# Kernel optimization log

Hardware: AMD Instinct MI355X
Metric: run time of the kernel (lower is better)

## Reference

```python
import math
import jax, jax.numpy as jnp
from jax import lax
import numpy as np

D_MODEL = 1024
BATCH = 16
SEQ = 256
DEPTH = 4
DEC_BATCH = 2
DEC_SEQ = 1024
PAST_LEN = 512

GRID_W = 64
D_MIX = D_MODEL
H_A = 4
DA = 64
H_B = 4
DB = 64
NA_ROWS = 8
NA_COLS = 16
NA_QCB = 16
NA_KCB = NA_QCB + NA_COLS
H_C = 4
DC = 64
CHUNK = 64
D_FF = 4 * D_MODEL
QBLK = 128
ROPE_BASE = 10000.0
EPS = 1e-5
ALPHA = (2 * DEPTH) ** 0.25
BETA = (8 * DEPTH) ** -0.25
A_QK = H_A * 2 * DA
A_V = H_A * 2 * DA
B_W = H_B * DB
C_W = H_C * DC
C_GATES = 4 * H_C
IN_SIZES = (A_QK, A_QK, A_V, B_W, B_W, B_W, C_W, C_W, C_W, C_W, C_GATES)
N_IN = A_QK * 2 + A_V + 3 * B_W + 4 * C_W + C_GATES


def layer_norm(x, g, b):
    xf = x.astype(jnp.float32)
    mu = jnp.mean(xf, -1, keepdims=True)
    var = jnp.mean(jnp.square(xf - mu), -1, keepdims=True)
    return ((xf - mu) * lax.rsqrt(var + EPS) * g.astype(jnp.float32) + b.astype(jnp.float32)).astype(x.dtype)


def head_rms(x, g):
    xf = x.astype(jnp.float32)
    return xf * lax.rsqrt(jnp.mean(xf * xf, -1, keepdims=True) + EPS) * g.astype(jnp.float32)


def merge_heads(x):
    b, h, n, d = x.shape
    return x.transpose(0, 2, 1, 3).reshape(b, n, h * d)


def split_proj(p, gate_bias):
    b, n, _ = p.shape
    offs = np.cumsum(IN_SIZES)[:-1].tolist()
    aq, ak, av, bq, bk, bv, cq, ck, cv, co, cg = jnp.split(p, offs, axis=-1)
    two = lambda t: t.reshape(b, n, H_A, 2, DA).transpose(0, 2, 1, 3, 4)
    heads = lambda t, h: t.reshape(b, n, h, -1).transpose(0, 2, 1, 3)
    gates = (cg + gate_bias).astype(jnp.float32).reshape(b, n, 4, H_C).transpose(0, 2, 3, 1)
    return (two(aq), two(ak), heads(av, H_A), heads(bq, H_B), heads(bk, H_B), heads(bv, H_B),
            heads(cq, H_C), heads(ck, H_C), heads(cv, H_C), heads(co, H_C), gates)


def map_query_blocks(fn, q):
    b, h, nq = q.shape[:3]
    nb = nq // QBLK
    qb = jnp.moveaxis(q.reshape(b, h, nb, QBLK, *q.shape[3:]), 2, 0)
    out = lax.map(fn, qb)
    return jnp.moveaxis(out, 0, 2).reshape(b, h, nq, -1)


def rope_1d(x, cos, sin):
    half = x.shape[-1] // 2
    x1, x2 = x[..., :half], x[..., half:]
    return jnp.concatenate([x1 * cos - x2 * sin, x1 * sin + x2 * cos], axis=-1)


def axial_rope(x):
    n = x.shape[2]
    dh = DA // 2
    nf = dh // 2
    freqs = ROPE_BASE ** (-jnp.arange(nf, dtype=jnp.float32) / nf)
    t = jnp.arange(n)
    row = (t // GRID_W).astype(jnp.float32)
    col = (t % GRID_W).astype(jnp.float32)
    ar = (row[:, None] * freqs).reshape(n, 1, nf)
    ac = (col[:, None] * freqs).reshape(n, 1, nf)
    xf = x.astype(jnp.float32)
    out = jnp.concatenate([rope_1d(xf[..., :dh], jnp.cos(ar), jnp.sin(ar)),
                           rope_1d(xf[..., dh:], jnp.cos(ac), jnp.sin(ac))], axis=-1)
    return out.astype(x.dtype)


def diff_lambda_value(lp, lam_init):
    lp = lp.astype(jnp.float32)
    return jnp.exp(jnp.sum(lp[0] * lp[1])) - jnp.exp(jnp.sum(lp[2] * lp[3])) + lam_init


def diff_attention(q, k, v, lam, g, lam_init):
    scale = DA ** -0.5

    def block(qb):
        s = jnp.einsum('bhqmd,bhkmd->bhmqk', qb, k).astype(jnp.float32) * scale
        p = jax.nn.softmax(s, axis=-1)
        a = p[:, :, 0] - lam * p[:, :, 1]
        return jnp.einsum('bhqk,bhkv->bhqv', a.astype(v.dtype), v)

    o = map_query_blocks(block, q)
    return (head_rms(o, g) * (1.0 - lam_init)).astype(v.dtype)


def dense_attention(q, k, v):
    scale = q.shape[-1] ** -0.5

    def block(qb):
        s = jnp.einsum('bhqd,bhkd->bhqk', qb, k).astype(jnp.float32) * scale
        p = jax.nn.softmax(s, axis=-1)
        return jnp.einsum('bhqk,bhkd->bhqd', p.astype(v.dtype), v)

    return map_query_blocks(block, q)


def neighbourhood_attention(q, k, v, ctx_k, ctx_v, rpb):
    b, h, n, d = q.shape
    rows = n // GRID_W
    kh = min(NA_ROWS, rows)
    ncb = GRID_W // NA_QCB
    r = jnp.arange(rows)
    key_rows = jnp.clip(r - kh // 2, 0, rows - kh)[:, None] + jnp.arange(kh)[None, :]
    qcol = jnp.arange(GRID_W).reshape(ncb, NA_QCB)
    win_start = jnp.clip(qcol - NA_COLS // 2, 0, GRID_W - NA_COLS)
    blk_start = jnp.clip(jnp.arange(ncb) * NA_QCB - NA_COLS // 2, 0, GRID_W - NA_KCB)
    key_cols = blk_start[:, None] + jnp.arange(NA_KCB)[None, :]
    kc = key_cols[:, None, :]
    valid = (kc >= win_start[..., None]) & (kc < win_start[..., None] + NA_COLS)
    dr = key_rows - r[:, None] + NA_ROWS - 1
    dc = kc - qcol[..., None] + NA_COLS - 1
    bias = jnp.take(jnp.take(rpb, dr, axis=1, mode='clip'), dc, axis=3, mode='clip').astype(jnp.float32)
    bias = jnp.where(valid, bias, -jnp.inf).transpose(0, 1, 3, 4, 2, 5)
    qg = q.reshape(b, h, rows, ncb, NA_QCB, d)
    gather = lambda t: jnp.take(jnp.take(t.reshape(b, h, rows, GRID_W, d), key_rows, axis=2), key_cols, axis=4)
    kg = gather(k)
    vg = gather(v)
    scale = d ** -0.5
    s_loc = jnp.einsum('bhrjcd,bhrijkd->bhrjcik', qg, kg).astype(jnp.float32) * scale + bias[None]
    nloc = kh * NA_KCB
    s_loc = s_loc.reshape(b, h, rows, ncb, NA_QCB, nloc)
    s_ctx = jnp.einsum('bhrjcd,bhld->bhrjcl', qg, ctx_k).astype(jnp.float32) * scale
    p = jax.nn.softmax(jnp.concatenate([s_loc, s_ctx], axis=-1), axis=-1).astype(v.dtype)
    p_loc = p[..., :nloc].reshape(b, h, rows, ncb, NA_QCB, kh, NA_KCB)
    o = (jnp.einsum('bhrjcik,bhrijkd->bhrjcd', p_loc, vg)
         + jnp.einsum('bhrjcl,bhld->bhrjcd', p[..., nloc:], ctx_v))
    return o.reshape(b, h, n, d)


def mlstm_chunked(q, k, v, ig, lf, c0, n0, m0):
    b, h, n, _ = q.shape
    nc = n // CHUNK
    chunks = lambda t: jnp.moveaxis(t.reshape(b, h, nc, CHUNK, *t.shape[3:]), 2, 0)
    tri = jnp.tril(jnp.ones((CHUNK, CHUNK), bool))

    def step(carry, xs):
        cm, nm, m = carry
        qc, kc, vc, ic, fc = xs
        bcum = jnp.cumsum(fc, axis=-1)
        dmat = jnp.where(tri, bcum[..., :, None] - bcum[..., None, :] + ic[..., None, :], -jnp.inf)
        inter = bcum + m[..., None]
        m_t = jnp.maximum(inter, jnp.max(dmat, -1))
        s = jnp.einsum('bhtd,bhsd->bhts', qc, kc) * jnp.exp(dmat - m_t[..., None])
        e = jnp.exp(inter - m_t)
        num = e[..., None] * jnp.einsum('bhtd,bhdv->bhtv', qc, cm) + jnp.einsum('bhts,bhsv->bhtv', s, vc)
        den = e * jnp.einsum('bhtd,bhd->bht', qc, nm) + jnp.sum(s, -1)
        hout = num / jnp.maximum(jnp.abs(den), jnp.exp(-m_t))[..., None]
        b_tot = bcum[..., -1]
        g = b_tot[..., None] - bcum + ic
        m_new = jnp.maximum(b_tot + m, jnp.max(g, -1))
        decay = jnp.exp(b_tot + m - m_new)
        wk = jnp.exp(g - m_new[..., None])
        c_new = decay[..., None, None] * cm + jnp.einsum('bhs,bhsd,bhsv->bhdv', wk, kc, vc)
        n_new = decay[..., None] * nm + jnp.einsum('bhs,bhsd->bhd', wk, kc)
        return (c_new, n_new, m_new), hout

    (cf, nf, mf), hs = lax.scan(step, (c0, n0, m0), tuple(chunks(t) for t in (q, k, v, ig, lf)))
    return jnp.moveaxis(hs, 0, 2).reshape(b, h, n, -1), cf, nf, mf


def mlstm_mix(q, k, v, o, gates, g, c0, n0, m0):
    f32 = jnp.float32
    qf = q.astype(f32) * DC ** -0.5
    kf, vf = k.astype(f32), v.astype(f32)
    c0, n0, m0 = c0.astype(f32), n0.astype(f32), m0.astype(f32)
    i_fw, f_fw, i_bw, f_bw = gates[:, 0], gates[:, 1], gates[:, 2], gates[:, 3]
    h_f, cf, nf, mf = mlstm_chunked(qf, kf, vf, i_fw, jax.nn.log_sigmoid(f_fw), c0[:, 0], n0[:, 0], m0[:, 0])
    flip = lambda t: jnp.flip(t, axis=2)
    h_b, cb, nb, mb = mlstm_chunked(flip(qf), flip(kf), flip(vf), flip(i_bw), flip(jax.nn.log_sigmoid(f_bw)),
                                    c0[:, 1], n0[:, 1], m0[:, 1])
    hsum = h_f + flip(h_b)
    out = head_rms(hsum, g[:, None, :]) * jax.nn.sigmoid(o.astype(f32))
    return (out.astype(q.dtype), jnp.stack([cf, cb], 1), jnp.stack([nf, nb], 1), jnp.stack([mf, mb], 1))


def adaln(cond, w, b):
    return jnp.split(jax.nn.silu(cond) @ w + b, 6, axis=-1)


def channel_mix(x, shift, scale, gate, w1, w2, g, b):
    hmod = x * (1 + scale) + shift
    y = jnp.square(jax.nn.relu(hmod @ w1)) @ w2
    return layer_norm(ALPHA * x + gate * y, g, b)


def context_mix(h, wi, gb, lam, lam_init, dg, mg):
    b, l, _ = h.shape
    aq, ak, av, bq, bk, bv, cq, ck, cv, co, gates = split_proj(h @ wi, gb)
    oa = diff_attention(aq, ak, av, lam, dg, lam_init)
    ob = dense_attention(bq, bk, bv)
    zc = jnp.zeros((b, 2, H_C, DC, DC), jnp.float32)
    zn = jnp.zeros((b, 2, H_C, DC), jnp.float32)
    zm = jnp.zeros((b, 2, H_C), jnp.float32)
    oc, sc, sn, sm = mlstm_mix(cq, ck, cv, co, gates, mg, zc, zn, zm)
    mix = jnp.concatenate([merge_heads(oa), merge_heads(ob), merge_heads(oc)], -1).astype(h.dtype)
    return mix, ak.reshape(b, H_A, l, 2 * DA), av, bk, bv, sc, sn, sm


def latent_mix(h, wi, gb, lam, lam_init, dg, mg, rpb, ca_k, ca_v, cb_k, cb_v, s_c, s_n, s_m):
    b = h.shape[0]
    aq, ak, av, bq, bk, bv, cq, ck, cv, co, gates = split_proj(h @ wi, gb)
    lc = ca_k.shape[2]
    ka = jnp.concatenate([ca_k.reshape(b, H_A, lc, 2, DA).astype(ak.dtype), axial_rope(ak)], axis=2)
    va = jnp.concatenate([ca_v.astype(av.dtype), av], axis=2)
    oa = diff_attention(axial_rope(aq), ka, va, lam, dg, lam_init)
    ob = neighbourhood_attention(bq, bk, bv, cb_k.astype(bk.dtype), cb_v.astype(bv.dtype), rpb)
    oc, _, _, _ = mlstm_mix(cq, ck, cv, co, gates, mg, s_c, s_n, s_m)
    return jnp.concatenate([merge_heads(oa), merge_heads(ob), merge_heads(oc)], -1).astype(h.dtype)


def setup_inputs(seed: int = 0) -> dict:
# ... rest of the reference not shown
```

## Files before the change

kernel.hip:

```cpp
#include <hip/hip_runtime.h>
#include <hip/hip_cooperative_groups.h>
#include <cstdio>
namespace cg = cooperative_groups;

#ifndef IM
#define IM 0xffff
#endif
#ifndef IM
#define IM 0xffff
#endif
#ifndef DUPM
#define DUPM 0
#endif
#ifndef PHM
#define PHM 0xffff
#endif
#ifndef SINGLE_LAUNCH
#define SINGLE_LAUNCH 1
#endif

#define LAS __attribute__((address_space(3)))
typedef unsigned short bf16_t;
typedef __attribute__((ext_vector_type(8))) short bf16x8;
typedef __attribute__((ext_vector_type(4))) short bf16x4;
// ... 53 lines not shown
#define VTID ((int)(threadIdx.x & 255))
constexpr int HALF_LDS = 73728;
constexpr int LDS_BYTES = 2 * HALF_LDS;
DI int opaque_v(int x) { asm volatile("" : "+v"(x)); return x; }
DI int opaque_s(int x) { x = __builtin_amdgcn_readfirstlane(x); asm volatile("" : "+s"(x)); return x; }
DI size_t opaque_zero() { size_t z = 0; asm volatile("" : "+s"(z)); return z; }
DI unsigned char* opaque_ws(unsigned char* w) { return w + opaque_zero(); }
DI float* opaque_out(float* w) { return w + opaque_zero(); }
DI unsigned short f2bf(float x) { unsigned u = __float_as_uint(x); u += 0x7fffu + ((u >> 16) & 1u); return (unsigned short)(u >> 16); }
DI float bf2f(unsigned short h) { return __uint_as_float(((unsigned)h) << 16); }
DI unsigned pack2(float a, float b) { return (unsigned)f2bf(a) | ((unsigned)f2bf(b) << 16); }
DI f32x4 mfma16(bf16x8 a, bf16x8 b, f32x4 c) { return __builtin_amdgcn_mfma_f32_16x16x32_bf16(a, b, c, 0, 0, 0); }
DI float fexp2(float x) { return __builtin_amdgcn_exp2f(x); }
DI bf16x8 pack8(float a0, float a1, float a2, float a3, float a4, float a5, float a6, float a7) {
    uint4 u;
    asm volatile("s_nop 1\n\tv_cvt_pk_bf16_f32 %0, %4, %5\n\tv_cvt_pk_bf16_f32 %1, %6, %7\n\tv_cvt_pk_bf16_f32 %2, %8, %9\n\tv_cvt_pk_bf16_f32 %3, %10, %11\n\ts_nop 1"
                 : "=&v"(u.x), "=&v"(u.y), "=&v"(u.z), "=&v"(u.w)
                 : "v"(a0), "v"(a1), "v"(a2), "v"(a3), "v"(a4), "v"(a5), "v"(a6), "v"(a7));
    return __builtin_bit_cast(bf16x8, u);
}
DI bf16x8 cat4(bf16x4 a, bf16x4 b) { return __builtin_shufflevector(a, b, 0, 1, 2, 3, 4, 5, 6, 7); }
DI float wave_sum(float v) {
#pragma unroll
    for (int o = 32; o > 0; o >>= 1) v += __shfl_xor(v, o);
    return v;
}
DI float grp_sum(float v) { v += __shfl_xor(v, 16); v += __shfl_xor(v, 32); return v; }
DI float grp_max(float v) { v = fmaxf(v, __shfl_xor(v, 16)); v = fmaxf(v, __shfl_xor(v, 32)); return v; }

DI void transpose_job(const float* __restrict__ src, bf16_t* __restrict__ dst, int R, int C, int Cpad, int nmat, float* tile, bool blocked = false) {
    const int tid = VTID;
    const int rt = R >> 6, ct = Cpad >> 6, per = rt * ct, total = per * nmat;
    for (int it = VBID; it < total; it += VGRID) {
        const int mat = it / per, rem = it - mat * per;
        const int r0 = (rem / ct) << 6, c0 = (rem % ct) << 6;
        const float* s = src + (size_t)mat * R * C;
        bf16_t* d = dst + (size_t)mat * Cpad * R;
#pragma unroll
        for (int i = 0; i < 4; ++i) {
            const int r = (tid >> 4) + 16 * i, c = (tid & 15) * 4;
            float4 v = make_float4(0.f, 0.f, 0.f, 0.f);
            if (c0 + c < C) v = *(const float4*)(s + (size_t)(r0 + r) * C + c0 + c);
            tile[r * 65 + c + 0] = v.x; tile[r * 65 + c + 1] = v.y; tile[r * 65 + c + 2] = v.z; tile[r * 65 + c + 3] = v.w;
        }
        __syncthreads();
        {
            const int c = tid >> 2, rs = (tid & 3) * 16;
            uint4 o0, o1;
            o0.x = pack2(tile[(rs + 0) * 65 + c], tile[(rs + 1) * 65 + c]);
            o0.y = pack2(tile[(rs + 2) * 65 + c], tile[(rs + 3) * 65 + c]);
            o0.z = pack2(tile[(rs + 4) * 65 + c], tile[(rs + 5) * 65 + c]);
            o0.w = pack2(tile[(rs + 6) * 65 + c], tile[(rs + 7) * 65 + c]);
            o1.x = pack2(tile[(rs + 8) * 65 + c], tile[(rs + 9) * 65 + c]);
            o1.y = pack2(tile[(rs + 10) * 65 + c], tile[(rs + 11) * 65 + c]);
            o1.z = pack2(tile[(rs + 12) * 65 + c], tile[(rs + 13) * 65 + c]);
            o1.w = pack2(tile[(rs + 14) * 65 + c], tile[(rs + 15) * 65 + c]);
            uint4* dp = blocked ? (uint4*)(d + ((size_t)((r0 + rs) >> 5) * Cpad + (c0 + c)) * 32 + ((r0 + rs) & 31))
                                : (uint4*)(d + (size_t)(c0 + c) * R + r0 + rs);
            dp[0] = o0; dp[1] = o1;
        }
        __syncthreads();
    }
}

DI void convert_job(const float* __restrict__ src, bf16_t* __restrict__ dst, size_t n) {
    for (size_t i = ((size_t)VBID * 256 + VTID) * 8; i < n; i += (size_t)VGRID * 256 * 8) {
        const float4 a = *(const float4*)(src + i), b = *(const float4*)(src + i + 4);
        uint4 o; o.x = pack2(a.x, a.y); o.y = pack2(a.z, a.w); o.z = pack2(b.x, b.y); o.w = pack2(b.z, b.w);
        *(uint4*)(dst + i) = o;
    }
}

DI void prep0(const Params& pin, unsigned char* smem) {
    const Params& p = pin; unsigned char* const ws_ = opaque_ws(pin.ws); float* const out_ = opaque_out(pin.out); const int tid = opaque_v(VTID);
    {
        float* sl = (float*)smem; float* red = (float*)(smem + 12288);
        for (int i = tid; i < 3072; i += 256) {
            const int cnd = i >> 10, k = i & 1023;
            const float v = (cnd == 0) ? p.c_ctx[k] : p.c[(cnd - 1) * 1024 + k];
            sl[i] = v / (1.f + __expf(-v));
        }
        __syncthreads();
        float* mod = (float*)(ws_ + OFF_MOD);
        const int kg = tid >> 4, cl = tid & 15;
        for (int it = VBID; it < 384; it += VGRID) {
            const int l = it / 96, j0 = (it % 96) * 64;
            const float* w = p.ada_w + (size_t)l * 1024 * 6144 + j0 + cl * 4;
            float4 a0 = make_float4(0, 0, 0, 0), a1 = a0, a2 = a0;
#pragma unroll 8
            for (int kk = 0; kk < 64; ++kk) {
                const int k = kg * 64 + kk;
                const float4 wv = *(const float4*)(w + (size_t)k * 6144);
                const float s0 = sl[k], s1 = sl[1024 + k], s2 = sl[2048 + k];
                a0.x += s0 * wv.x; a0.y += s0 * wv.y; a0.z += s0 * wv.z; a0.w += s0 * wv.w;
                a1.x += s1 * wv.x; a1.y += s1 * wv.y; a1.z += s1 * wv.z; a1.w += s1 * wv.w;
                a2.x += s2 * wv.x; a2.y += s2 * wv.y; a2.z += s2 * wv.z; a2.w += s2 * wv.w;
            }
            __syncthreads();
            float* r = red + kg * 192 + cl * 4;
            r[0] = a0.x; r[1] = a0.y; r[2] = a0.z; r[3] = a0.w;
            r[64] = a1.x; r[65] = a1.y; r[66] = a1.z; r[67] = a1.w;
            r[128] = a2.x; r[129] = a2.y; r[130] = a2.z; r[131] = a2.w;
            __syncthreads();
            if (tid < 192) {
                const int cnd = tid >> 6, col = tid & 63;
                float s = 0.f;
#pragma unroll
                for (int q = 0; q < 16; ++q) s += red[q * 192 + tid];
                mod[(l * 3 + cnd) * 6144 + j0 + col] = s + p.ada_b[l * 6144 + j0 + col];
            }
        }
        __syncthreads();
    }
    if (VBID == VGRID - 1) {
        float* rope = (float*)(ws_ + OFF_ROPE);
        for (int i = tid; i < 1024; i += 256) {
            const int pos = i >> 4, j = i & 15;
            const float freq = powf(10000.f, -(float)j / 16.f);
            float s, c; sincosf((float)pos * freq, &s, &c);
            rope[i] = c; rope[1024 + i] = s;
        }
        if (tid < 4) {
            const float* lp = p.diff_lambda + tid * 256;
            float s1 = 0.f, s2 = 0.f;
            for (int i = 0; i < 64; ++i) { s1 += lp[i] * lp[64 + i]; s2 += lp[128 + i] * lp[192 + i]; }
            const float li = 0.8f - 0.6f * expf(-0.3f * (float)tid);
            float* lam = (float*)(ws_ + OFF_LAM);
            lam[tid * 2] = expf(s1) - expf(s2) + li; lam[tid * 2 + 1] = li;
        }
    }
    float* tile = (float*)smem;
    transpose_job(p.w_in, (bf16_t*)(ws_ + OFF_WT_IN), 1024, NIN, NINP, 4, tile);
    transpose_job(p.w_out, (bf16_t*)(ws_ + OFF_WT_OUT), 1024, 1024, 1024, 4, tile);
    transpose_job(p.w_mlp1, (bf16_t*)(ws_ + OFF_WT_1), 1024, 4096, 4096, 4, tile);
    transpose_job(p.w_mlp2, (bf16_t*)(ws_ + OFF_WT_2), 4096, 1024, 1024, 4, tile);
    transpose_job(p.cache_a_v, (bf16_t*)(ws_ + OFF_CAVT), 512, 128, 128, 32, tile, true);
    transpose_job(p.cache_b_v, (bf16_t*)(ws_ + OFF_CBVT), 512, 64, 64, 32, tile, true);
    transpose_job(p.state_c, (bf16_t*)(ws_ + OFF_C0T), 64, 64, 64, 64, tile);
    convert_job(p.cache_a_k, (bf16_t*)(ws_ + OFF_CAK), (size_t)32 * 512 * 128);
    convert_job(p.cache_b_k, (bf16_t*)(ws_ + OFF_CBK), (size_t)32 * 512 * 64);
}

DI void prep1(const Params& pin) {
    const Params& p = pin; unsigned char* const ws_ = opaque_ws(pin.ws); float* const out_ = opaque_out(pin.out); const int tid_ = opaque_v(threadIdx.x); const int lane = tid_ & 63, wave = tid_ >> 6;
    const float* mod = (const float*)(ws_ + OFF_MOD);
    float* X = (float*)(ws_ + OFF_X);
    bf16_t* H = (bf16_t*)(ws_ + OFF_H);
    for (int row = blockIdx.x * 8 + wave; row < NTOK; row += gridDim.x * 8) {
        const float* src = row < NCTX ? p.x_prompt + (size_t)row * 1024 : p.x_sample + (size_t)(row - NCTX) * 1024;
        const int cnd = row < NCTX ? 0 : 1 + ((row - NCTX) >> 10);
        const float* md = mod + (size_t)cnd * 6144;
#pragma unroll
        for (int j = 0; j < 4; ++j) {
            const int c = lane * 4 + 256 * j;
            const float4 v = *(const float4*)(src + c);
            *(float4*)(X + (size_t)row * 1024 + c) = v;
            const float4 sh = *(const float4*)(md + c), sc = *(const float4*)(md + 1024 + c);
            uint2 o; o.x = pack2(v.x * (1.f + sc.x) + sh.x, v.y * (1.f + sc.y) + sh.y);
            o.y = pack2(v.z * (1.f + sc.z) + sh.z, v.w * (1.f + sc.w) + sh.w);
            *(uint2*)(H + (size_t)row * 1024 + c) = o;
        }
    }
}

enum { EPI_INPROJ = 0, EPI_LN1 = 1, EPI_RELU2 = 2, EPI_LN2 = 3 };

DI void epi_inproj(const Params& p, unsigned char* ws_, float* out_, int layer, const float* T, int rowbase, int colbase, int lane) {
    if (colbase >= NIN) return;
    bf16_t* P = (bf16_t*)(ws_ + OFF_P);
    const bool latent = rowbase >= NCTX;
    const int seq_tok0 = latent ? (NCTX + ((rowbase - NCTX) & ~1023)) : (rowbase & ~255);
    const int nseq = latent ? 1024 : 256;
    const int bctx = seq_tok0 >> 8;
    const int n0 = rowbase - seq_tok0;
    if (colbase >= 3328) {
        float* G = (float*)(ws_ + OFF_G);
        const float bias = p.gate_bias[layer * 16 + (lane & 15)];
        for (int rr = 0; rr < 16; ++rr) {
            const int r = rr * 4 + (lane >> 4);
            G[(size_t)(rowbase + r) * 16 + (lane & 15)] = T[r * 65 + (lane & 15)] + bias;
        }
        return;
    }
    bool toP = false, rope = false, toT = false, toO = false;
    size_t toff = 0, obase = 0; int tW = 0, tcr = 0, ohd = 64, ocr = 0;
    if (colbase < 1024) { toP = true; rope = latent; if (colbase >= 512) { toO = !latent; obase = O_AK; ohd = 128; ocr = colbase - 512; } }
    else if (colbase < 1536) { toT = true; toff = OFF_PT_AV; tW = 512; tcr = colbase - 1024; toO = !latent; obase = O_AV; ohd = 128; ocr = tcr; }
    else if (colbase < 1792) { toP = true; }
    else if (colbase < 2048) { toP = true; toO = !latent; obase = O_BK; ohd = 64; ocr = colbase - 1792; }
    else if (colbase < 2304) { toT = true; toff = OFF_PT_BV; tW = 256; tcr = colbase - 2048; toO = !latent; obase = O_BV; ohd = 64; ocr = tcr; }
    else if (colbase < 2560) { toP = true; }
    else if (colbase < 2816) { toP = true; toT = true; toff = OFF_PT_CK; tW = 256; tcr = colbase - 2560; }
    else if (colbase < 3072) { toT = true; toff = OFF_PT_CV; tW = 256; tcr = colbase - 2816; }
    else { toP = true; }
    if (toO) {
        const int h = ocr / ohd, w = ocr - h * ohd + lane;
        float* O = out_ + obase + (((size_t)(bctx * 4 + layer) * 4 + h) * 256 + n0) * ohd + w;
#pragma unroll 4
        for (int r = 0; r < 64; ++r) O[(size_t)r * ohd] = T[r * 65 + lane];
    }
    if (toP) {
        bf16_t* Pp = P + (size_t)rowbase * NIN + colbase + lane;
        if (rope) {
            const float* rc = (const float*)(ws_ + OFF_ROPE);
            const float* rs = rc + 1024;
#pragma unroll 4
            for (int r = 0; r < 64; ++r) {
                const float v = T[r * 65 + lane], vp = T[r * 65 + (lane ^ 16)];
                const int t = n0 + r;
                const int pos = (lane < 32) ? (t >> 6) : (t & 63);
                const float c = rc[pos * 16 + (lane & 15)], sn = rs[pos * 16 + (lane & 15)];
                const float o = (lane & 16) ? (vp * sn + v * c) : (v * c - vp * sn);
                Pp[(size_t)r * NIN] = f2bf(o);
            }
        } else {
#pragma unroll 4
            for (int r = 0; r < 64; ++r) Pp[(size_t)r * NIN] = f2bf(T[r * 65 + lane]);
        }
    }
    if (toT) {
        const int n = n0 + lane;
        bf16_t* Tp = (bf16_t*)(ws_ + toff) + (size_t)seq_tok0 * tW + ((size_t)(n >> 5) * tW + tcr) * 32 + (n & 31);
#pragma unroll 4
        for (int c = 0; c < 64; ++c) Tp[(size_t)c * 32] = f2bf(T[lane * 65 + c]);
    }
}

template <int WHICH>
DI void epi_ln(const Params& p, unsigned char* ws_, float* out_, int l, float* T, int tm, int tn, int wn, int rowbase, int colbase, int lane, int tid) {
    const float* mod = (const float*)(ws_ + OFF_MOD);
    float* X = (float*)(ws_ + OFF_X);
    bf16_t* H = (bf16_t*)(ws_ + OFF_H);
    const int cnd = rowbase < NCTX ? 0 : 1 + ((rowbase - NCTX) >> 10);
    const float* md = mod + (size_t)(l * 3 + cnd) * 6144;
    const int col = colbase + lane;
    const bool last = (WHICH == 2 && l == 3);
    float s1 = 0.f, s2 = 0.f;
#pragma unroll 8
    for (int c = 0; c < 64; ++c) { const float v = T[lane * 65 + c]; s1 += v; s2 += v * v; }
    unsigned long long* stats = (unsigned long long*)(ws_ + OFF_STATS);
    __hip_atomic_store(stats + (size_t)(rowbase + lane) * 16 + tn * 2 + wn,
                       ((unsigned long long)__float_as_uint(s2) << 32) | (unsigned long long)__float_as_uint(s1), __ATOMIC_RELAXED, __HIP_MEMORY_SCOPE_AGENT);
    unsigned* cnt = (unsigned*)(ws_ + OFF_LNCNT) + (l * 2 + (WHICH - 1)) * 48 + tm;
    asm volatile("s_waitcnt vmcnt(0)" ::: "memory");
    __syncthreads();
    if (tid == 0) {
        (void)__hip_atomic_fetch_add(cnt, 1u, __ATOMIC_RELAXED, __HIP_MEMORY_SCOPE_AGENT);
        unsigned sp = 0;
        while (__hip_atomic_load(cnt, __ATOMIC_RELAXED, __HIP_MEMORY_SCOPE_AGENT) < 8u) { __builtin_amdgcn_s_sleep(1); if (++sp > (1u << 22)) break; }
    }
    __syncthreads();
    float t1 = 0.f, t2 = 0.f;
    {
        unsigned long long* sp8 = stats + (size_t)(rowbase + lane) * 16;
        unsigned long long a[16];
#pragma unroll
        for (int q = 0; q < 16; ++q) a[q] = __hip_atomic_load(sp8 + q, __ATOMIC_RELAXED, __HIP_MEMORY_SCOPE_AGENT);
#pragma unroll
        for (int q = 0; q < 16; ++q) { t1 += __uint_as_float((unsigned)a[q]); t2 += __uint_as_float((unsigned)(a[q] >> 32)); }
    }
    const float mu = t1 * (1.f / 1024.f);
    const float rstd = rsqrtf(fmaxf(t2 * (1.f / 1024.f) - mu * mu, 0.f) + LN_EPS);
    const float lng = (WHICH == 1 ? p.ln1_g : p.ln2_g)[l * 1024 + col], lnb = (WHICH == 1 ? p.ln1_b : p.ln2_b)[l * 1024 + col];
    if (last) {
        float* op = out_ + (size_t)rowbase * 1024 + col;
#pragma unroll 8
        for (int r = 0; r < 64; ++r) op[(size_t)r * 1024] = (T[r * 65 + lane] - __shfl(mu, r)) * __shfl(rstd, r) * lng + lnb;
    } else {
        const float* nmd = (WHICH == 1) ? md : mod + (size_t)((l + 1) * 3 + cnd) * 6144;
        const float sh = nmd[(WHICH == 1 ? 3072 : 0) + col], sc1p = 1.f + nmd[(WHICH == 1 ? 4096 : 1024) + col];
        float* xp = X + (size_t)rowbase * 1024 + col;
        bf16_t* hp = H + (size_t)rowbase * 1024 + col;
#pragma unroll 8
        for (int r = 0; r < 64; ++r) {
            const float o = (T[r * 65 + lane] - __shfl(mu, r)) * __shfl(rstd, r) * lng + lnb;
            xp[(size_t)r * 1024] = o;
            hp[(size_t)r * 1024] = f2bf(o * sc1p + sh);
        }
    }
}

template <int EPI>
DI void gemm_phase(const Params& pin, int layer, size_t offA, size_t offB, int ntn, int K, int ldc,
                   unsigned char* smem) {
    const Params& p = pin; unsigned char* const ws_ = opaque_ws(pin.ws); float* const out_ = opaque_out(pin.out); const int tid = opaque_v(threadIdx.x), lane = tid & 63, wave = opaque_s(tid >> 6);
    const bf16_t* __restrict__ A = (const bf16_t*)(ws_ + offA); const bf16_t* __restrict__ Bt = (const bf16_t*)(ws_ + offB);
    const int wm = wave >> 1, wn = wave & 1;
    const int lr = lane & 15, g = lane >> 4;
    const int ntm = NTOK / 256;
    const int ntiles = ntm * ntn, nk = K >> 6;
    constexpr int STAGE = 49152;
    for (int tile = blockIdx.x; tile < ntiles; tile += gridDim.x) {
        const int tm = tile % ntm, tn = tile / ntm;
        const int m0 = tm * 256, n0 = tn * 128;
        f32x4 acc[4][4];
#pragma unroll
        for (int mi = 0; mi < 4; ++mi)
#pragma unroll
            for (int ni = 0; ni < 4; ++ni) acc[mi][ni] = (f32x4){0.f, 0.f, 0.f, 0.f};
        const bf16_t* Ag = A + (size_t)m0 * K;
        const bf16_t* Bg = Bt + (size_t)n0 * K;
        const bf16_t* ag = Ag + (size_t)(wave * 32 + (lane >> 3)) * K + (((lane & 7) ^ (lane >> 3)) << 3);
        const bf16_t* bg = Bg + (size_t)(wave * 16 + (lane >> 3)) * K + (((lane & 7) ^ (lane >> 3)) << 3);
#pragma unroll
        for (int st = 0; st < 2; ++st) {
            unsigned char* dst = smem + st * STAGE;
#pragma unroll
            for (int j = 0; j < 4; ++j)
                __builtin_amdgcn_global_load_lds((const unsigned*)(ag + (size_t)j * 8 * K + st * 64), (LAS unsigned*)(dst + (wave * 4 + j) * 1024), 16, 0, 0);
#pragma unroll
            for (int j = 0; j < 2; ++j)
                __builtin_amdgcn_global_load_lds((const unsigned*)(bg + (size_t)j * 8 * K + st * 64), (LAS unsigned*)(dst + 32768 + (wave * 2 + j) * 1024), 16, 0, 0);
        }
        for (int kt = 0; kt < nk; ++kt) {
            if (kt + 1 < nk) asm volatile("s_waitcnt vmcnt(6)" ::: "memory");
            else asm volatile("s_waitcnt vmcnt(0)" ::: "memory");
            asm volatile("s_waitcnt lgkmcnt(0)" ::: "memory");
            __builtin_amdgcn_s_barrier();
            if (kt + 2 < nk) {
                unsigned char* dst = smem + ((kt + 2) % 3) * STAGE;
                const int k0 = (kt + 2) << 6;
#pragma unroll
                for (int j = 0; j < 4; ++j)
                    __builtin_amdgcn_global_load_lds((const unsigned*)(ag + (size_t)j * 8 * K + k0), (LAS unsigned*)(dst + (wave * 4 + j) * 1024), 16, 0, 0);
#pragma unroll
                for (int j = 0; j < 2; ++j)
                    __builtin_amdgcn_global_load_lds((const unsigned*)(bg + (size_t)j * 8 * K + k0), (LAS unsigned*)(dst + 32768 + (wave * 2 + j) * 1024), 16, 0, 0);
            }
            const unsigned char* cur = smem + (kt % 3) * STAGE;
#pragma unroll
            for (int kk = 0; kk < 2; ++kk) {
                bf16x8 af[4], bfr[4];
#pragma unroll
                for (int mi = 0; mi < 4; ++mi) {
                    const int row = wm * 64 + mi * 16 + lr;
                    af[mi] = *(const bf16x8*)(cur + row * 128 + (((kk * 4 + g) ^ (row & 7)) << 4));
                }
#pragma unroll
                for (int ni = 0; ni < 4; ++ni) {
                    const int row = wn * 64 + ni * 16 + lr;
                    bfr[ni] = *(const bf16x8*)(cur + 32768 + row * 128 + (((kk * 4 + g) ^ (row & 7)) << 4));
                }
#pragma unroll
                for (int mi = 0; mi < 4; ++mi)
#pragma unroll
                    for (int ni = 0; ni < 4; ++ni) acc[mi][ni] = mfma16(af[mi], bfr[ni], acc[mi][ni]);
            }
        }
        asm volatile("s_waitcnt lgkmcnt(0)" ::: "memory");
        __builtin_amdgcn_s_barrier();
        if (EPI == EPI_LN1 || EPI == EPI_LN2) {
            const int rb = m0 + wm * 64, cb = n0 + wn * 64;
            const int cnd = rb < NCTX ? 0 : 1 + ((rb - NCTX) >> 10);
            const float* gp = (const float*)(ws_ + OFF_MOD) + (size_t)(layer * 3 + cnd) * 6144 + (EPI == EPI_LN1 ? 2048 : 5120) + cb + lr;
            const float* xp = (const float*)(ws_ + OFF_X) + (size_t)(rb + 4 * g) * 1024 + cb + lr;
            float gt[4];
#pragma unroll
            for (int ni = 0; ni < 4; ++ni) gt[ni] = gp[ni * 16];
#pragma unroll
            for (int mh = 0; mh < 2; ++mh) {
                f32x4 xv[2][4];
#pragma unroll
                for (int m2 = 0; m2 < 2; ++m2)
#pragma unroll
                    for (int ni = 0; ni < 4; ++ni)
#pragma unroll
                        for (int i = 0; i < 4; ++i) xv[m2][ni][i] = xp[(size_t)((mh * 2 + m2) * 16 + i) * 1024 + ni * 16];
#pragma unroll
                for (int m2 = 0; m2 < 2; ++m2)
#pragma unroll
                    for (int ni = 0; ni < 4; ++ni)
#pragma unroll
                        for (int i = 0; i < 4; ++i) acc[mh * 2 + m2][ni][i] = ALPHA * xv[m2][ni][i] + gt[ni] * acc[mh * 2 + m2][ni][i];
                __builtin_amdgcn_sched_barrier(0);
            }
        }
        float* T = (float*)smem + wave * (64 * 65);
#pragma unroll
        for (int mi = 0; mi < 4; ++mi)
#pragma unroll
            for (int ni = 0; ni < 4; ++ni)
#pragma unroll
                for (int i = 0; i < 4; ++i) T[(mi * 16 + 4 * g + i) * 65 + ni * 16 + lr] = acc[mi][ni][i];
        const int rowbase = m0 + wm * 64, colbase = n0 + wn * 64;
        if (EPI == EPI_INPROJ) {
            epi_inproj(p, ws_, out_, layer, T, rowbase, colbase, lane);
        } else if (EPI == EPI_LN1) {
            epi_ln<1>(p, ws_, out_, layer, T, tm, tn, wn, rowbase, colbase, lane, tid);
        } else if (EPI == EPI_LN2) {
            epi_ln<2>(p, ws_, out_, layer, T, tm, tn, wn, rowbase, colbase, lane, tid);
        } else {
            bf16_t* U = (bf16_t*)(ws_ + OFF_U) + (size_t)rowbase * ldc + colbase + lane;
#pragma unroll 4
            for (int r = 0; r < 64; ++r) { const float v = fmaxf(T[r * 65 + lane], 0.f); U[(size_t)r * ldc] = f2bf(v * v); }
        }
        __syncthreads();
    }
}

template <int NMAP, int DV>
struct AttnSt { f32x4 O[NMAP][DV / 16]; float m[NMAP]; float l[NMAP]; };
template <int NMAP, int DV>
struct UnitFrags { bf16x8 k[NMAP][2][2]; bf16x8 v[DV / 16]; };

template <int NMAP, int DV>
struct TileGeom {
    static constexpr int KROW = NMAP * 128, KBYTES = 64 * KROW, VUNIT = DV * 64, TBYTES = KBYTES + 2 * VUNIT;
};
DI int kswz(int row) { return (row & 3) | (((row >> 3) & 3) << 2); }

template <int NMAP, int DV>
DI void stage_tile(unsigned char* buf, const bf16_t* kg, int kstride, const bf16_t* vg, int vunit, int wave, int lane) {
    typedef TileGeom<NMAP, DV> TG;
    if (NMAP == 2) {
#pragma unroll
        for (int j = 0; j < 4; ++j) {
            const int jj = wave * 4 + j, row = jj * 4 + (lane >> 4), lc = (lane & 15) ^ kswz(row);
            __builtin_amdgcn_global_load_lds((const unsigned*)(kg + (size_t)row * kstride + lc * 8), (LAS unsigned*)(buf + jj * 1024), 16, 0, 0);
        }
    } else {
#pragma unroll
        for (int j = 0; j < 2; ++j) {
            const int jj = wave * 2 + j, row = jj * 8 + (lane >> 3), lc = (lane & 7) ^ (kswz(row) >> 1);
            __builtin_amdgcn_global_load_lds((const unsigned*)(kg + (size_t)row * kstride + lc * 8), (LAS unsigned*)(buf + jj * 1024), 16, 0, 0);
        }
    }
    constexpr int VI = TG::VUNIT / 1024, PER = 2 * VI / 4;
#pragma unroll
    for (int j = 0; j < PER; ++j) {
        const int jj = wave * PER + j, unit = jj / VI, piece = jj % VI;
        __builtin_amdgcn_global_load_lds((const unsigned*)(vg + (size_t)unit * vunit + piece * 512 + lane * 8),
                                         (LAS unsigned*)(buf + TG::KBYTES + jj * 1024), 16, 0, 0);
    }
}

template <int NMAP, int DV>
DI void lds_unit(UnitFrags<NMAP, DV>& f, const unsigned char* buf, int rowbase, int voff, int lr, int g) {
    typedef TileGeom<NMAP, DV> TG;
#pragma unroll
    for (int b = 0; b < 2; ++b) {
        const int row = rowbase + (lr >> 2) * 8 + (lr & 3) + 4 * b, sw = kswz(row);
        if (NMAP == 2) {
#pragma unroll
            for (int m = 0; m < NMAP; ++m)
#pragma unroll
                for (int kk = 0; kk < 2; ++kk) f.k[m][b][kk] = *(const bf16x8*)(buf + row * 256 + (((m * 8 + kk * 4 + g) ^ sw) << 4));
        } else {
#pragma unroll
            for (int kk = 0; kk < 2; ++kk) f.k[0][b][kk] = *(const bf16x8*)(buf + row * 128 + (((kk * 4 + g) ^ (sw >> 1)) << 4));
        }
    }
#pragma unroll
    for (int vb = 0; vb < DV / 16; ++vb) f.v[vb] = *(const bf16x8*)(buf + TG::KBYTES + voff + (vb * 16 + lr) * 64);
}

template <int DV>
DI void lds_unit_sel(UnitFrags<1, DV>& f, const unsigned char* buf, int rowbase, int voff, int lr, int g, int msel) {
    typedef TileGeom<2, DV> TG;
#pragma unroll
    for (int b = 0; b < 2; ++b) {
        const int row = rowbase + (lr >> 2) * 8 + (lr & 3) + 4 * b, sw = kswz(row);
#pragma unroll
        for (int kk = 0; kk < 2; ++kk) f.k[0][b][kk] = *(const bf16x8*)(buf + row * 256 + (((msel * 8 + kk * 4 + g) ^ sw) << 4));
    }
#pragma unroll
    for (int vb = 0; vb < DV / 16; ++vb) f.v[vb] = *(const bf16x8*)(buf + TG::KBYTES + voff + (vb * 16 + lr) * 64);
}

template <int NMAP, int DV, class SrcFn, class CompFn>
DI void tile_pipeline(unsigned char* tiles, int nt, int wave, int lane, SrcFn src, CompFn comp) {
    typedef TileGeom<NMAP, DV> TG;
    {
        const bf16_t *kg, *vg; int ks, vu;
        src(0, kg, ks, vg, vu);
        stage_tile<NMAP, DV>(tiles, kg, ks, vg, vu, wave, lane);
    }
    asm volatile("s_waitcnt vmcnt(0)" ::: "memory");
    __syncthreads();
    for (int t = 0; t < nt; ++t) {
        unsigned char* cur = tiles + (t & 1) * TG::TBYTES;
        if (t + 1 < nt) {
            const bf16_t *kg, *vg; int ks, vu;
            src(t + 1, kg, ks, vg, vu);
            stage_tile<NMAP, DV>(tiles + ((t + 1) & 1) * TG::TBYTES, kg, ks, vg, vu, wave, lane);
        }
        comp(t, cur);
        asm volatile("s_waitcnt vmcnt(0)" ::: "memory");
        __syncthreads();
    }
}

template <int NMAP, int DV, bool HASBIAS>
DI void compute_unit(AttnSt<NMAP, DV>& st, const UnitFrags<NMAP, DV>& f, const bf16x8 (&qf)[NMAP][2], float sc, const float (&bias)[8]) {
    bf16x8 pk[NMAP];
#pragma unroll
    for (int m = 0; m < NMAP; ++m) {
        f32x4 sa = (f32x4){0.f, 0.f, 0.f, 0.f}, sb = sa;
        sa = mfma16(f.k[m][0][0], qf[m][0], sa); sa = mfma16(f.k[m][0][1], qf[m][1], sa);
        sb = mfma16(f.k[m][1][0], qf[m][0], sb); sb = mfma16(f.k[m][1][1], qf[m][1], sb);
        float s[8];
#pragma unroll
        for (int j = 0; j < 4; ++j) { s[j] = sa[j] * sc; s[4 + j] = sb[j] * sc; }
        if (HASBIAS) {
#pragma unroll
            for (int j = 0; j < 8; ++j) s[j] += bias[j];
        }
        float mx = fmaxf(fmaxf(fmaxf(s[0], s[1]), fmaxf(s[2], s[3])), fmaxf(fmaxf(s[4], s[5]), fmaxf(s[6], s[7])));
        mx = grp_max(mx);
        const float mnew = fmaxf(st.m[m], mx);
        const float alpha = fexp2(st.m[m] - mnew);
        float ps = 0.f;
#pragma unroll
        for (int j = 0; j < 8; ++j) { s[j] = fexp2(s[j] - mnew); ps += s[j]; }
        st.l[m] = st.l[m] * alpha + ps; st.m[m] = mnew;
        if (__builtin_amdgcn_ballot_w64(alpha != 1.f) != 0ull) {
#pragma unroll
            for (int vb = 0; vb < DV / 16; ++vb) st.O[m][vb] *= alpha;
        }
        pk[m] = pack8(s[0], s[1], s[2], s[3], s[4], s[5], s[6], s[7]);
    }
#pragma unroll
    for (int vb = 0; vb < DV / 16; ++vb) {
#pragma unroll
        for (int m = 0; m < NMAP; ++m) st.O[m][vb] = mfma16(f.v[vb], pk[m], st.O[m][vb]);
    }
}

template <int NMAP, int DV>
DI void attn_init(AttnSt<NMAP, DV>& st) {
#pragma unroll
    for (int m = 0; m < NMAP; ++m) {
        st.m[m] = -INFINITY; st.l[m] = 0.f;
#pragma unroll
        for (int vb = 0; vb < DV / 16; ++vb) st.O[m][vb] = (f32x4){0.f, 0.f, 0.f, 0.f};
    }
}

template <bool LAT>
DI void item_diffattn(const Params& pin, int l, int seq, int h, int qt, unsigned char* smem, int wave, int lane) {
    const Params& p = pin; unsigned char* const ws_ = opaque_ws(pin.ws); float* const out_ = opaque_out(pin.out); lane = opaque_v(lane); wave = opaque_s(wave);
    const int lr = lane & 15, g = lane >> 4;
    const int nseq = LAT ? 1024 : 256;
    const int tok0 = LAT ? NCTX + seq * 1024 : seq * 256;
    const bf16_t* P = (const bf16_t*)(ws_ + OFF_P);
    const int q0 = qt * 64 + wave * 16;
    bf16x8 qf[2][2];
    {
        const bf16_t* qp = P + (size_t)(tok0 + q0 + lr) * NIN + h * 128 + 8 * g;
#pragma unroll
        for (int m = 0; m < 2; ++m)
#pragma unroll
            for (int kk = 0; kk < 2; ++kk) qf[m][kk] = *(const bf16x8*)(qp + m * 64 + kk * 32);
    }
    AttnSt<2, 128> st;
    attn_init<2, 128>(st);
    const float sc = 0.125f * LOG2E;
    const size_t hb = (size_t)((seq * 4 + l) * 4 + h);
    const bf16_t* kc = (const bf16_t*)(ws_ + OFF_CAK) + hb * 512 * 128;
    const bf16_t* vc = (const bf16_t*)(ws_ + OFF_CAVT) + hb * 128 * 512;
    const bf16_t* kn = P + (size_t)tok0 * NIN + 512 + h * 128;
    const bf16_t* vn = (const bf16_t*)(ws_ + OFF_PT_AV) + (size_t)tok0 * 512 + (size_t)(h * 128) * 32;
    const int ncache = LAT ? 8 : 0;
    __syncthreads();
    tile_pipeline<2, 128>(smem, ncache + nseq / 64, wave, lane,
        [&](int t, const bf16_t*& kg, int& ks, const bf16_t*& vg, int& vu) {
            if (t < ncache) { kg = kc + (size_t)t * 64 * 128; ks = 128; vg = vc + (size_t)(2 * t) * 128 * 32; vu = 128 * 32; }
            else { const int tt = t - ncache; kg = kn + (size_t)tt * 64 * NIN; ks = NIN; vg = vn + (size_t)(2 * tt) * 512 * 32; vu = 512 * 32; }
        },
        [&](int t, const unsigned char* buf) {
            const float nob[8] = {0.f, 0.f, 0.f, 0.f, 0.f, 0.f, 0.f, 0.f};
#pragma unroll 1
            for (int half = 0; half < 2; ++half) {
                UnitFrags<2, 128> f;
                lds_unit<2, 128>(f, buf, 32 * half, half * TileGeom<2, 128>::VUNIT + g * 16, lr, g);
                compute_unit<2, 128, false>(st, f, qf, sc, nob);
            }
        });
    const float inv0 = 1.f / grp_sum(st.l[0]), inv1 = 1.f / grp_sum(st.l[1]);
    const float* lamp = (const float*)(ws_ + OFF_LAM);
    const float lam = lamp[l * 2], lam_init = lamp[l * 2 + 1];
    const float c1 = lam * inv1;
    float ss = 0.f;
#pragma unroll
    for (int vb = 0; vb < 8; ++vb)
#pragma unroll
        for (int i = 0; i < 4; ++i) {
            const float o = st.O[0][vb][i] * inv0 - st.O[1][vb][i] * c1;
            st.O[0][vb][i] = o; ss += o * o;
        }
    ss = grp_sum(ss);
    const float r = rsqrtf(ss * (1.f / 128.f) + LN_EPS) * (1.f - lam_init);
    bf16_t* MIX = (bf16_t*)(ws_ + OFF_MIX) + (size_t)(tok0 + q0 + lr) * 1024 + h * 128;
    const float* gn = p.diff_norm_g + l * 128;
#pragma unroll
    for (int vb = 0; vb < 8; ++vb) {
        const int v = vb * 16 + 4 * g;
        const float4 g4 = *(const float4*)(gn + v);
        uint2 o; o.x = pack2(st.O[0][vb][0] * r * g4.x, st.O[0][vb][1] * r * g4.y);
        o.y = pack2(st.O[0][vb][2] * r * g4.z, st.O[0][vb][3] * r * g4.w);
        *(uint2*)(MIX + v) = o;
    }
}

DI void item_diffattn_lat(const Params& pin, int l, int seq, int h, int qt32, unsigned char* smem, int wave, int lane) {
    const Params& p = pin; unsigned char* const ws_ = opaque_ws(pin.ws); float* const out_ = opaque_out(pin.out); lane = opaque_v(lane); wave = opaque_s(wave);
    const int lr = lane & 15, g = lane >> 4;
    const int tok0 = NCTX + seq * 1024;
    const bf16_t* P = (const bf16_t*)(ws_ + OFF_P);
    const int msel = wave & 1;
    const int q0 = qt32 * 32 + (wave >> 1) * 16;
    bf16x8 qf[1][2];
    {
        const bf16_t* qp = P + (size_t)(tok0 + q0 + lr) * NIN + h * 128 + msel * 64 + 8 * g;
        qf[0][0] = *(const bf16x8*)(qp); qf[0][1] = *(const bf16x8*)(qp + 32);
    }
    AttnSt<1, 128> st;
    attn_init<1, 128>(st);
    const float sc = 0.125f * LOG2E;
    const size_t hb = (size_t)((seq * 4 + l) * 4 + h);
    const bf16_t* kc = (const bf16_t*)(ws_ + OFF_CAK) + hb * 512 * 128;
    const bf16_t* vc = (const bf16_t*)(ws_ + OFF_CAVT) + hb * 128 * 512;
    const bf16_t* kn = P + (size_t)tok0 * NIN + 512 + h * 128;
    const bf16_t* vn = (const bf16_t*)(ws_ + OFF_PT_AV) + (size_t)tok0 * 512 + (size_t)(h * 128) * 32;
    __syncthreads();
    tile_pipeline<2, 128>(smem, 24, wave, lane,
        [&](int t, const bf16_t*& kg, int& ks, const bf16_t*& vg, int& vu) {
            if (t < 8) { kg = kc + (size_t)t * 64 * 128; ks = 128; vg = vc + (size_t)(2 * t) * 128 * 32; vu = 128 * 32; }
            else { const int tt = t - 8; kg = kn + (size_t)tt * 64 * NIN; ks = NIN; vg = vn + (size_t)(2 * tt) * 512 * 32; vu = 512 * 32; }
        },
        [&](int t, const unsigned char* buf) {
            const float nob[8] = {0.f, 0.f, 0.f, 0.f, 0.f, 0.f, 0.f, 0.f};
#pragma unroll
            for (int half = 0; half < 2; ++half) {
                UnitFrags<1, 128> f;
                lds_unit_sel<128>(f, buf, 32 * half, half * TileGeom<2, 128>::VUNIT + g * 16, lr, g, msel);
                compute_unit<1, 128, false>(st, f, qf, sc, nob);
            }
        });
    const float* lamp = (const float*)(ws_ + OFF_LAM);
    const float lam = lamp[l * 2], lam_init = lamp[l * 2 + 1];
    const float inv = (msel ? lam : 1.f) / grp_sum(st.l[0]);
    float* xb = (float*)smem + (wave >> 1) * 32 * 64 + lane;
    if (msel) {
#pragma unroll
        for (int vb = 0; vb < 8; ++vb)
#pragma unroll
            for (int i = 0; i < 4; ++i) xb[(vb * 4 + i) * 64] = st.O[0][vb][i] * inv;
    }
    __syncthreads();
    if (msel) return;
// ... 485 lines not shown
```

Measured before the change: 1.598 ms.

## Deepen GEMM prefetch to three stages and double-buffer LDS fragment reads

The GEMM main loop now keeps three global-to-LDS stages in flight instead of two. It also reads LDS fragments into two register sets (two k-halves), so the LDS reads for the next half-tile are issued while MFMAs run on the current one. Scheduling barriers pin this interleave in place. The aim is to hide LDS read latency and global load latency behind MFMA work, at the cost of more VGPRs for the extra fragment buffers and a more intricate vmcnt/barrier protocol.

```diff
diff --git a/kernel.hip b/kernel.hip
--- a/kernel.hip
+++ b/kernel.hip
@@ -379,50 +379,53 @@
         const bf16_t* Bg = Bt + (size_t)n0 * K;
         const bf16_t* ag = Ag + (size_t)(wave * 32 + (lane >> 3)) * K + (((lane & 7) ^ (lane >> 3)) << 3);
         const bf16_t* bg = Bg + (size_t)(wave * 16 + (lane >> 3)) * K + (((lane & 7) ^ (lane >> 3)) << 3);
-#pragma unroll
-        for (int st = 0; st < 2; ++st) {
-            unsigned char* dst = smem + st * STAGE;
+        auto stage = [&](int t) {
+            unsigned char* dst = smem + (t % 3) * STAGE;
+            const int k0 = t << 6;
 #pragma unroll
             for (int j = 0; j < 4; ++j)
-                __builtin_amdgcn_global_load_lds((const unsigned*)(ag + (size_t)j * 8 * K + st * 64), (LAS unsigned*)(dst + (wave * 4 + j) * 1024), 16, 0, 0);
+                __builtin_amdgcn_global_load_lds((const unsigned*)(ag + (size_t)j * 8 * K + k0), (LAS unsigned*)(dst + (wave * 4 + j) * 1024), 16, 0, 0);
 #pragma unroll
             for (int j = 0; j < 2; ++j)
-                __builtin_amdgcn_global_load_lds((const unsigned*)(bg + (size_t)j * 8 * K + st * 64), (LAS unsigned*)(dst + 32768 + (wave * 2 + j) * 1024), 16, 0, 0);
-        }
+                __builtin_amdgcn_global_load_lds((const unsigned*)(bg + (size_t)j * 8 * K + k0), (LAS unsigned*)(dst + 32768 + (wave * 2 + j) * 1024), 16, 0, 0);
+        };
+        auto read_half = [&](int t, int kk, bf16x8 (&af)[4], bf16x8 (&bfr)[4]) {
+            const unsigned char* cur = smem + (t % 3) * STAGE;
+#pragma unroll
+            for (int mi = 0; mi < 4; ++mi) {
+                const int row = wm * 64 + mi * 16 + lr;
+                af[mi] = *(const bf16x8*)(cur + row * 128 + (((kk * 4 + g) ^ (row & 7)) << 4));
+            }
+#pragma unroll
+            for (int ni = 0; ni < 4; ++ni) {
+                const int row = wn * 64 + ni * 16 + lr;
+                bfr[ni] = *(const bf16x8*)(cur + 32768 + row * 128 + (((kk * 4 + g) ^ (row & 7)) << 4));
+            }
+        };
+        stage(0); stage(1); stage(2);
+        bf16x8 a0[4], b0[4], a1[4], b1[4];
+        asm volatile("s_waitcnt vmcnt(12)" ::: "memory");
+        asm volatile("s_waitcnt lgkmcnt(0)" ::: "memory");
+        __builtin_amdgcn_s_barrier();
+        read_half(0, 0, a0, b0);
         for (int kt = 0; kt < nk; ++kt) {
-            if (kt + 1 < nk) asm volatile("s_waitcnt vmcnt(6)" ::: "memory");
+            read_half(kt, 1, a1, b1);
+#pragma unroll
+            for (int mi = 0; mi < 4; ++mi)
+#pragma unroll
+                for (int ni = 0; ni < 4; ++ni) acc[mi][ni] = mfma16(a0[mi], b0[ni], acc[mi][ni]);
+            __builtin_amdgcn_sched_barrier(0);
+            if (kt + 2 < nk) asm volatile("s_waitcnt vmcnt(6)" ::: "memory");
             else asm volatile("s_waitcnt vmcnt(0)" ::: "memory");
             asm volatile("s_waitcnt lgkmcnt(0)" ::: "memory");
             __builtin_amdgcn_s_barrier();
-            if (kt + 2 < nk) {
-                unsigned char* dst = smem + ((kt + 2) % 3) * STAGE;
-                const int k0 = (kt + 2) << 6;
-#pragma unroll
-                for (int j = 0; j < 4; ++j)
-                    __builtin_amdgcn_global_load_lds((const unsigned*)(ag + (size_t)j * 8 * K + k0), (LAS unsigned*)(dst + (wave * 4 + j) * 1024), 16, 0, 0);
-#pragma unroll
-                for (int j = 0; j < 2; ++j)
-                    __builtin_amdgcn_global_load_lds((const unsigned*)(bg + (size_t)j * 8 * K + k0), (LAS unsigned*)(dst + 32768 + (wave * 2 + j) * 1024), 16, 0, 0);
-            }
-            const unsigned char* cur = smem + (kt % 3) * STAGE;
-#pragma unroll
-            for (int kk = 0; kk < 2; ++kk) {
-                bf16x8 af[4], bfr[4];
-#pragma unroll
-                for (int mi = 0; mi < 4; ++mi) {
-                    const int row = wm * 64 + mi * 16 + lr;
-                    af[mi] = *(const bf16x8*)(cur + row * 128 + (((kk * 4 + g) ^ (row & 7)) << 4));
-                }
-#pragma unroll
-                for (int ni = 0; ni < 4; ++ni) {
-                    const int row = wn * 64 + ni * 16 + lr;
-                    bfr[ni] = *(const bf16x8*)(cur + 32768 + row * 128 + (((kk * 4 + g) ^ (row & 7)) << 4));
-                }
-#pragma unroll
-                for (int mi = 0; mi < 4; ++mi)
-#pragma unroll
-                    for (int ni = 0; ni < 4; ++ni) acc[mi][ni] = mfma16(af[mi], bfr[ni], acc[mi][ni]);
-            }
+            if (kt + 3 < nk) stage(kt + 3);
+            if (kt + 1 < nk) read_half(kt + 1, 0, a0, b0);
+#pragma unroll
+            for (int mi = 0; mi < 4; ++mi)
+#pragma unroll
+                for (int ni = 0; ni < 4; ++ni) acc[mi][ni] = mfma16(a1[mi], b1[ni], acc[mi][ni]);
+            __builtin_amdgcn_sched_barrier(0);
         }
         asm volatile("s_waitcnt lgkmcnt(0)" ::: "memory");
         __builtin_amdgcn_s_barrier();
```

Measured after the change: 1.547 ms. 3.2% less time.
